# Kernel tuning notes

Measured on AMD Instinct MI355X. Metric: run time of the kernel, lower is better.

## Reference

```python
import jax, jax.numpy as jnp
from jax import lax

D_MODEL = 1024
BATCH = 16
SEQ = 256
DEPTH = 2
DEC_BATCH = 2
DEC_SEQ = 2048

GRID_W = 64
N_EVEN = (DEPTH + 1) // 2
N_ODD = DEPTH // 2
N_DIR = 2
CONV_W = D_MODEL
CONV_TAPS = 3
WKV_W = D_MODEL
WKV_HEAD_DIM = 64
WKV_HEADS = WKV_W // WKV_HEAD_DIM
DECAY_RANK = 64
ICLR_RANK = 64
GN_EPS = 64e-5
GLA_HEADS = 4
GLA_DK_TOTAL = D_MODEL // 2
GLA_DV_TOTAL = D_MODEL
GLA_DK = GLA_DK_TOTAL // GLA_HEADS
GLA_DV = GLA_DV_TOTAL // GLA_HEADS
GLA_GATE_RANK = 16
GLA_GATE_NORM = 16.0
GLA_CHUNK = 64
EVEN_IN = 4 * CONV_W + 4 * WKV_W
ODD_IN = 2 * GLA_DK_TOTAL + 2 * GLA_DV_TOTAL
EVEN_SPLITS = [CONV_W, 2 * CONV_W, 3 * CONV_W, 4 * CONV_W, 4 * CONV_W + WKV_W, 4 * CONV_W + 2 * WKV_W, 4 * CONV_W + 3 * WKV_W]
ODD_SPLITS = [GLA_DK_TOTAL, 2 * GLA_DK_TOTAL, 2 * GLA_DK_TOTAL + GLA_DV_TOTAL]
NORM_EPS = 1e-6


def _rmsnorm(x, g):
    xf = x.astype(jnp.float32)
    y = xf * lax.rsqrt(jnp.mean(xf * xf, axis=-1, keepdims=True) + NORM_EPS)
    return (y * g.astype(jnp.float32)).astype(x.dtype)


def _short_conv(u, w, row_len):
    b, t, ch = u.shape
    ug = u.reshape(b, t // row_len, row_len, ch)
    up = jnp.pad(ug, ((0, 0), (0, 0), (1, 1), (0, 0)))
    y = w[0] * up[:, :, :-2] + w[1] * up[:, :, 1:-1] + w[2] * up[:, :, 2:]
    return y.reshape(b, t, ch)


def _orient(xf, xb):
    return jnp.stack([xf, jnp.flip(xb, axis=1)], axis=0)


def _unorient(o):
    return o[0] + jnp.flip(o[1], axis=1)


def _wkv7_scan(r, w, k, kk, a, v, s0):
    def step(s, inp):
        r_t, w_t, k_t, kk_t, a_t, v_t = inp
        s_kk = jnp.einsum('zbhvk,zbhk->zbhv', s, kk_t)
        s = (s * w_t[..., None, :] - s_kk[..., :, None] * (kk_t * a_t)[..., None, :]
             + v_t[..., :, None] * k_t[..., None, :])
        return s, jnp.einsum('zbhvk,zbhk->zbhv', s, r_t)
    xs = tuple(jnp.moveaxis(z, 2, 0) for z in (r, w, k, kk, a, v))
    s_fin, o = lax.scan(step, s0, xs)
    return jnp.moveaxis(o, 0, 2), s_fin


def _gla_chunk_scan(q, k, v, g, s0):
    z, b, t, h, _ = q.shape
    n = t // GLA_CHUNK

    def chunks(x):
        return x.reshape(z, b, n, GLA_CHUNK, h, x.shape[-1]).transpose(2, 0, 1, 4, 3, 5)

    mask = jnp.tril(jnp.ones((GLA_CHUNK, GLA_CHUNK), dtype=bool))

    def step(s, inp):
        q_c, k_c, v_c, g_c = inp
        bc = jnp.cumsum(g_c, axis=-2)
        b_last = bc[..., -1:, :]
        qe = q_c * jnp.exp(bc)
        ke = k_c * jnp.exp(-bc)
        att = jnp.where(mask, jnp.einsum('zbhid,zbhjd->zbhij', qe, ke), 0.0)
        o = jnp.einsum('zbhij,zbhje->zbhie', att, v_c) + jnp.einsum('zbhid,zbhde->zbhie', qe, s)
        s = (jnp.exp(b_last)[..., 0, :, None] * s
             + jnp.einsum('zbhjd,zbhje->zbhde', k_c * jnp.exp(b_last - bc), v_c))
        return s, o

    s_fin, o = lax.scan(step, s0, (chunks(q), chunks(k), chunks(v), chunks(g)))
    o = o.transpose(1, 2, 0, 4, 3, 5).reshape(z, b, t, h, v.shape[-1])
    return o, s_fin


def _mixer_conv_wkv(h, s0, row_len, w_in, w_out, conv_w, w0, w1, w2, a0, a1, a2,
                    k_k, k_a, r_k, ln_w, ln_b):
    f32 = jnp.float32
    b, t, _ = h.shape
    heads = lambda z: z.reshape(z.shape[:-1] + (WKV_HEADS, WKV_HEAD_DIM))
    u, gb, gc, zc, r, k, v, zw = jnp.split(h @ w_in, EVEN_SPLITS, axis=-1)
    o_conv = jax.nn.silu(zc) * gb * _short_conv(gc * u, conv_w, row_len)
    hf = h.astype(f32)
    w_raw = w0[:, None, None, :] + jnp.einsum('zbtr,zrc->zbtc', jnp.tanh(jnp.einsum('btd,zdr->zbtr', hf, w1)), w2)
    decay = jnp.exp(-jnp.exp(-jax.nn.softplus(-w_raw) - 0.5))
    iclr = jax.nn.sigmoid(a0[:, None, None, :] + jnp.einsum('zbtr,zrc->zbtc', jnp.einsum('btd,zdr->zbtr', hf, a1), a2))
    rf, kf, vf = r.astype(f32), k.astype(f32), v.astype(f32)
    kk = heads(kf * k_k)
    kk = kk / jnp.maximum(jnp.sqrt(jnp.sum(kk * kk, axis=-1, keepdims=True)), 1e-12)
    k_mod = heads(kf[None] * (1.0 + (iclr - 1.0) * k_a))
    decay_h, iclr_h = heads(decay), heads(iclr)
    rh, vh = heads(rf), heads(vf)
    o, s_fin = _wkv7_scan(_orient(rh, rh), _orient(decay_h[0], decay_h[1]), _orient(k_mod[0], k_mod[1]),
                          _orient(kk, kk), _orient(iclr_h[0], iclr_h[1]), _orient(vh, vh), s0.astype(f32))
    o = _unorient(o)
    mu = jnp.mean(o, axis=-1, keepdims=True)
    var = jnp.mean(jnp.square(o - mu), axis=-1, keepdims=True)
    gn = ((o - mu) * lax.rsqrt(var + GN_EPS)).reshape(b, t, WKV_W) * ln_w + ln_b
    bonus = jnp.sum(rh[None] * k_mod * r_k, axis=(0, -1))[..., None] * vh
    o_wkv = (gn + bonus.reshape(b, t, WKV_W)) * jax.nn.silu(zw.astype(f32))
    y = jnp.concatenate([o_conv, o_wkv.astype(h.dtype)], axis=-1) @ w_out
    return y, s_fin


def _mixer_gla(h, s0, w_in, w_out, gk1, gk2, gk_b, g_norm):
    f32 = jnp.float32
    b, t, _ = h.shape
    kh = lambda z: z.reshape(z.shape[:-1] + (GLA_HEADS, GLA_DK))
    vhd = lambda z: z.reshape(z.shape[:-1] + (GLA_HEADS, GLA_DV))
    q, k, v, zg = jnp.split(h @ w_in, ODD_SPLITS, axis=-1)
    hf = h.astype(f32)
    g = jax.nn.log_sigmoid(jnp.einsum('zbtr,zrc->zbtc', jnp.einsum('btd,zdr->zbtr', hf, gk1), gk2)
                           + gk_b[:, None, None, :]) / GLA_GATE_NORM
    g = kh(g)
    qh = kh(q.astype(f32) * GLA_DK ** -0.5)
    khh = kh(k.astype(f32))
    vh = vhd(v.astype(f32))
    o, s_fin = _gla_chunk_scan(_orient(qh, qh), _orient(khh, khh), _orient(vh, vh),
                               _orient(g[0], g[1]), s0.astype(f32))
    o = _unorient(o)
    o = o * lax.rsqrt(jnp.mean(o * o, axis=-1, keepdims=True) + NORM_EPS) * g_norm
    o = o.reshape(b, t, GLA_DV_TOTAL) * jax.nn.silu(zg.astype(f32))
    return o.astype(h.dtype) @ w_out, s_fin


def _trunk(x, cvec, s_wkv, s_gla, row_len, norm_g, ada_w, ada_b, final_g, even, odd):
    f32 = jnp.float32
    new_wkv, new_gla = [], []
    cf = jax.nn.silu(cvec.astype(f32))
    for l in range(DEPTH):
        mod = cf @ ada_w[l].astype(f32) + ada_b[l].astype(f32)
        shift, scale, gate = jnp.split(mod[:, None, :], 3, axis=-1)
        h = (_rmsnorm(x, norm_g[l]).astype(f32) * (1.0 + scale) + shift).astype(x.dtype)
        i = l // 2
        if l % 2 == 0:
            y, s = _mixer_conv_wkv(h, jnp.swapaxes(s_wkv[:, i], 0, 1), row_len, *[p[i] for p in even])
            new_wkv.append(jnp.swapaxes(s, 0, 1))
        else:
            y, s = _mixer_gla(h, jnp.swapaxes(s_gla[:, i], 0, 1), *[p[i] for p in odd])
            new_gla.append(jnp.swapaxes(s, 0, 1))
        x = (x.astype(f32) + gate * y.astype(f32)).astype(x.dtype)
    return _rmsnorm(x, final_g), jnp.stack(new_wkv, axis=1), jnp.stack(new_gla, axis=1)


def setup_inputs(seed: int = 0) -> dict:
    key = jax.random.key(seed)
    ks = iter(jax.random.split(key, 40))
    f32 = jnp.float32
    nrm = lambda shape, s: jax.random.normal(next(ks), shape, f32) * s
    D = D_MODEL
    return {
        'x_prompt': nrm((BATCH, SEQ, D), 1.0),
        'x_sample': nrm((DEC_BATCH, DEC_SEQ, D), 1.0),
        'state_wkv': nrm((DEC_BATCH, N_EVEN, N_DIR, WKV_HEADS, WKV_HEAD_DIM, WKV_HEAD_DIM), 0.3),
        'state_gla': nrm((DEC_BATCH, N_ODD, N_DIR, GLA_HEADS, GLA_DK, GLA_DV), 0.3),
        'c': nrm((DEC_BATCH, D), 1.0),
        'c_ctx': nrm((D,), 1.0),
        'norm_g': 1.0 + nrm((DEPTH, D), 0.02),
        'ada_w': nrm((DEPTH, D, 3 * D), 0.5 * D ** -0.5),
        'ada_b': nrm((DEPTH, 3 * D), 0.01),
        'final_g': 1.0 + nrm((D,), 0.02),
        'e_w_in': nrm((N_EVEN, D, EVEN_IN), D ** -0.5),
        'e_w_out': nrm((N_EVEN, CONV_W + WKV_W, D), (CONV_W + WKV_W) ** -0.5),
        'conv_w': nrm((N_EVEN, CONV_TAPS, CONV_W), 0.5),
        'wkv_w0': jax.random.uniform(next(ks), (N_EVEN, N_DIR, WKV_W), f32, -6.0, 1.0),
        'wkv_w1': nrm((N_EVEN, N_DIR, D, DECAY_RANK), D ** -0.5),
        'wkv_w2': nrm((N_EVEN, N_DIR, DECAY_RANK, WKV_W), 0.1 * DECAY_RANK ** -0.5),
        'wkv_a0': nrm((N_EVEN, N_DIR, WKV_W), 0.5),
        'wkv_a1': nrm((N_EVEN, N_DIR, D, ICLR_RANK), D ** -0.5),
        'wkv_a2': nrm((N_EVEN, N_DIR, ICLR_RANK, WKV_W), 0.1 * ICLR_RANK ** -0.5),
        'wkv_k_k': 0.85 + nrm((N_EVEN, WKV_W), 0.1),
        'wkv_k_a': 1.0 + nrm((N_EVEN, WKV_W), 0.1),
        'wkv_r_k': nrm((N_EVEN, WKV_HEADS, WKV_HEAD_DIM), 0.1),
        'wkv_ln_w': 1.0 + nrm((N_EVEN, WKV_W), 0.02),
        'wkv_ln_b': nrm((N_EVEN, WKV_W), 0.01),
        'o_w_in': nrm((N_ODD, D, ODD_IN), D ** -0.5),
        'o_w_out': nrm((N_ODD, GLA_DV_TOTAL, D), GLA_DV_TOTAL ** -0.5),
        'gla_gk1': nrm((N_ODD, N_DIR, D, GLA_GATE_RANK), D ** -0.5),
        'gla_gk2': nrm((N_ODD, N_DIR, GLA_GATE_RANK, GLA_DK_TOTAL), GLA_GATE_RANK ** -0.5),
        'gla_gk_b': nrm((N_ODD, N_DIR, GLA_DK_TOTAL), 0.5),
        'gla_g_norm': 1.0 + nrm((N_ODD, GLA_DV), 0.02),
    }


def reference(x_prompt, x_sample, state_wkv, state_gla, c, c_ctx, norm_g, ada_w, ada_b, final_g,
              e_w_in, e_w_out, conv_w, wkv_w0, wkv_w1, wkv_w2, wkv_a0, wkv_a1, wkv_a2,
              wkv_k_k, wkv_k_a, wkv_r_k, wkv_ln_w, wkv_ln_b,
              o_w_in, o_w_out, gla_gk1, gla_gk2, gla_gk_b, gla_g_norm):
    even = (e_w_in, e_w_out, conv_w, wkv_w0, wkv_w1, wkv_w2, wkv_a0, wkv_a1, wkv_a2,
            wkv_k_k, wkv_k_a, wkv_r_k, wkv_ln_w, wkv_ln_b)
    odd = (o_w_in, o_w_out, gla_gk1, gla_gk2, gla_gk_b, gla_g_norm)
    n_ctx_req, ctx_len = x_prompt.shape[0], x_prompt.shape[1]
    zero_wkv = jnp.zeros((n_ctx_req,) + state_wkv.shape[1:], jnp.float32)
    zero_gla = jnp.zeros((n_ctx_req,) + state_gla.shape[1:], jnp.float32)
    y_prompt, new_state_wkv, new_state_gla = _trunk(x_prompt, c_ctx[None, :], zero_wkv, zero_gla, ctx_len,
                                                    norm_g, ada_w, ada_b, final_g, even, odd)
    y_sample, _, _ = _trunk(x_sample, c, state_wkv, state_gla, GRID_W,
                            norm_g, ada_w, ada_b, final_g, even, odd)
    return (y_prompt, y_sample, new_state_wkv, new_state_gla)
```

## Files before the change

kernel.hip:

```cpp
#include <hip/hip_runtime.h>
#include <hip/hip_cooperative_groups.h>
#include <cstdio>
namespace cg = cooperative_groups;

#define LAS __attribute__((address_space(3)))
typedef unsigned short bf16_t;
typedef short bf16x8 __attribute__((ext_vector_type(8)));
typedef float f32x4 __attribute__((ext_vector_type(4)));
typedef unsigned u32x4 __attribute__((ext_vector_type(4)));
typedef unsigned u32x2 __attribute__((ext_vector_type(2)));

#ifndef MULTI_LAUNCH
#define MULTI_LAUNCH 0
#endif

constexpr int D = 1024, NTOK = 8192, NPTOK = 4096;
constexpr int N0 = 8448;
constexpr int N1 = 3328;
constexpr int NTHR = 512;
constexpr int LDS_MAIN = 139264;
constexpr int LDS_BYTES = LDS_MAIN + 256;

constexpr size_t MB = 1024 * 1024;
constexpr size_t WS_CTL = 0;
// ... 3 lines not shown
constexpr size_t WS_BT0 = 2 * MB;
constexpr size_t WS_WT0O = WS_BT0 + (size_t)N0 * 1024 * 2;
constexpr size_t WS_BT1 = WS_WT0O + (size_t)1024 * 2048 * 2;
constexpr size_t WS_WT1O = WS_BT1 + (size_t)N1 * 1024 * 2;
constexpr size_t WS_H = WS_WT1O + (size_t)1024 * 1024 * 2;
constexpr size_t WS_OC = WS_H + (size_t)NTOK * 1024 * 2;
constexpr size_t WS_X1 = WS_OC + (size_t)NTOK * 2048 * 2;
constexpr size_t WS_P = WS_X1 + (size_t)NTOK * 1024 * 4;
constexpr size_t WS_P2 = WS_P + 64 * MB;
constexpr size_t WS_END = WS_P + (size_t)NTOK * N0 * 2;

struct Params {
    const float* in[30];
    float* out;
    unsigned char* ws;
    int ph_lo, ph_hi;
};

__device__ __forceinline__ float bf2f(bf16_t h) { return __uint_as_float(((unsigned)h) << 16); }
__device__ __forceinline__ bf16_t f2bf(float f) { unsigned u = __float_as_uint(f); u += 0x7FFFu + ((u >> 16) & 1u); return (bf16_t)(u >> 16); }
__device__ __forceinline__ unsigned pack2(float lo, float hi) { return (unsigned)f2bf(lo) | ((unsigned)f2bf(hi) << 16); }
__device__ __forceinline__ float bflo(unsigned w) { return __uint_as_float(w << 16); }
__device__ __forceinline__ float bfhi(unsigned w) { return __uint_as_float(w & 0xFFFF0000u); }
__device__ __forceinline__ float silu(float x) { return x / (1.f + __expf(-x)); }
__device__ __forceinline__ float wave_sum(float v) {
#pragma unroll
    for (int m = 32; m >= 1; m >>= 1) v += __shfl_xor(v, m, 64);
    return v;
}

typedef float f32x2_t __attribute__((ext_vector_type(2)));
typedef __bf16 bf16x2_t __attribute__((ext_vector_type(2)));
__device__ __forceinline__ unsigned pk2(float lo, float hi) { const f32x2_t v = {lo, hi}; return __builtin_bit_cast(unsigned, __builtin_convertvector(v, bf16x2_t)); }
__device__ __forceinline__ bf16_t f2bf_hw(float f) { return __builtin_bit_cast(bf16_t, (__bf16)f); }

__device__ __forceinline__ void lds_barrier() { asm volatile("s_waitcnt lgkmcnt(0)" ::: "memory"); __builtin_amdgcn_s_barrier(); asm volatile("" ::: "memory"); }

namespace pg8 {
constexpr int BM = 256, BK = 64, HALF = 128, HTB = HALF * BK * 2, NXCD = 8, WGM = 8;
__device__ __forceinline__ int lds_byte(int r, int c) { const int st = (r >> 4) * 2 + (c >> 5), rr = r & 15, cc = c & 31, ob = rr * 64 + cc * 2; return st * 1024 + (ob ^ (((ob >> 9) & 1) << 5)); }
__device__ __forceinline__ void stage_rc(int b, int& R, int& C) { const int st = b / 1024, sb = b % 1024, swz = sb ^ (((sb >> 9) & 1) << 5); R = (st >> 1) * 16 + swz / 64; C = (st & 1) * 32 + (swz % 64) / 2; }
__device__ __forceinline__ int perm32(int rho) { const int n = rho >> 4, i = rho & 15; return 8 * (i >> 2) + 4 * n + (i & 3); }

struct Unit { int pm, pn, ks; };
struct Gemm { const bf16_t* A; const bf16_t* Bt; int M, N, K, ld, KS; };

struct Order {
// ... 189 lines not shown
      if (it < NT) tjob_load(jc, cur);
      for (; it < NT; it += gridDim.x) {
          const int c4 = (tid & 31) * 4;
#pragma unroll
          for (int i = 0; i < 4; ++i) { const int kk = (tid >> 5) + 16 * i; tile[kk * 129 + c4] = cur[i][0]; tile[kk * 129 + c4 + 1] = cur[i][1]; tile[kk * 129 + c4 + 2] = cur[i][2]; tile[kk * 129 + c4 + 3] = cur[i][3]; }
          const int itn = it + gridDim.x;
          const TJob jn = tjob_of(p, itn < NT ? itn : 0);
          if (itn < NT) tjob_load(jn, nxt);
          __syncthreads();
#pragma unroll
          for (int q = 0; q < 2; ++q) { const int idx = tid + q * NTHR; const int nn = idx >> 3, k8 = (idx & 7) * 8;
              if (jc.n0 + nn < jc.N) { u32x4 o; o.x = pk2(tile[(k8 + 0) * 129 + nn], tile[(k8 + 1) * 129 + nn]); o.y = pk2(tile[(k8 + 2) * 129 + nn], tile[(k8 + 3) * 129 + nn]);
                  o.z = pk2(tile[(k8 + 4) * 129 + nn], tile[(k8 + 5) * 129 + nn]); o.w = pk2(tile[(k8 + 6) * 129 + nn], tile[(k8 + 7) * 129 + nn]);
                  *(u32x4*)(jc.dst + (size_t)(jc.drow0 + jc.n0 + nn) * jc.lddst + jc.k0 + k8) = o; } }
          __syncthreads();
          jc = jn;
#pragma unroll
          for (int i = 0; i < 4; ++i) cur[i] = nxt[i];
      } }
    { u32x4* z = (u32x4*)(BT1 + (size_t)3104 * 1024); const int n = 224 * 1024 * 2 / 16;
      for (int i = blockIdx.x * NTHR + tid; i < n; i += gridDim.x * NTHR) z[i] = (u32x4){0u, 0u, 0u, 0u}; }
}

__device__ void phase_h(const Params& p, int layer) {
    const int tid = threadIdx.x, wave = tid >> 6, lane = tid & 63;
    unsigned char* ws = p.ws;
    const float* MOD = (const float*)(ws + WS_MOD);
    bf16_t* H = (bf16_t*)(ws + WS_H);
    float* X1 = (float*)(ws + WS_X1);
    const float* Y = (const float*)(ws + WS_P);
    for (int tok = blockIdx.x * 8 + wave; tok < NTOK; tok += gridDim.x * 8) {
        const float* xr = tok < NPTOK ? p.in[0] + (size_t)tok * D : p.in[1] + (size_t)(tok - NPTOK) * D;
        const int cond = tok < NPTOK ? 0 : 1 + ((tok - NPTOK) >> 11);
        f32x4 xv[4]; float ss = 0.f;
#pragma unroll
        for (int i = 0; i < 4; ++i) { const int idx = i * 256 + lane * 4; xv[i] = *(const f32x4*)(xr + idx);
            if (layer == 1) { const f32x4 ya = *(const f32x4*)(Y + (size_t)tok * D + idx), yb = *(const f32x4*)(Y + (size_t)NTOK * D + (size_t)tok * D + idx);
                const f32x4 gt = *(const f32x4*)(MOD + (0 * 3 + cond) * 3072 + 2048 + idx);
                xv[i] = xv[i] + gt * (ya + yb); *(f32x4*)(X1 + (size_t)tok * D + idx) = xv[i]; }
            ss += xv[i][0] * xv[i][0] + xv[i][1] * xv[i][1] + xv[i][2] * xv[i][2] + xv[i][3] * xv[i][3]; }
        ss = wave_sum(ss);
        const float rstd = rsqrtf(ss * (1.f / 1024.f) + 1e-6f);
#pragma unroll
        for (int i = 0; i < 4; ++i) { const int idx = i * 256 + lane * 4;
            const f32x4 g = *(const f32x4*)(p.in[6] + layer * D + idx);
            const f32x4 sh = *(const f32x4*)(MOD + (layer * 3 + cond) * 3072 + idx), sc = *(const f32x4*)(MOD + (layer * 3 + cond) * 3072 + 1024 + idx);
            f32x4 h;
#pragma unroll
            for (int j = 0; j < 4; ++j) h[j] = xv[i][j] * rstd * g[j] * (1.f + sc[j]) + sh[j];
            u32x2 w; w.x = pack2(h[0], h[1]); w.y = pack2(h[2], h[3]);
            *(u32x2*)(H + (size_t)tok * D + idx) = w; }
    }
}

__device__ __forceinline__ f32x4 mma_nt(const bf16_t* A, int lda, const bf16_t* B, int ldb, int K, f32x4 acc, int fr, int fq) {
    for (int k0 = 0; k0 < K; k0 += 32) {
        const bf16x8 a = *(const bf16x8*)(A + fr * lda + k0 + fq * 8);
        const bf16x8 b = *(const bf16x8*)(B + fr * ldb + k0 + fq * 8);
        acc = __builtin_amdgcn_mfma_f32_16x16x32_bf16(a, b, acc, 0, 0, 0);
    }
    return acc;
}
__device__ __forceinline__ bf16x8 pack8(float a0, float a1, float a2, float a3, float a4, float a5, float a6, float a7) {
    u32x4 w; w.x = pack2(a0, a1); w.y = pack2(a2, a3); w.z = pack2(a4, a5); w.w = pack2(a6, a7);
    return __builtin_bit_cast(bf16x8, w);
}
__device__ __forceinline__ float dpp_add(float v, float o) { return v + o; }
__device__ __forceinline__ float wave_sum_fast(float v) {
    v += __int_as_float(__builtin_amdgcn_update_dpp(0, __float_as_int(v), 0xB1, 0xF, 0xF, true));
    v += __int_as_float(__builtin_amdgcn_update_dpp(0, __float_as_int(v), 0x4E, 0xF, 0xF, true));
    v += __int_as_float(__builtin_amdgcn_update_dpp(0, __float_as_int(v), 0x141, 0xF, 0xF, true));
    v += __int_as_float(__builtin_amdgcn_update_dpp(0, __float_as_int(v), 0x140, 0xF, 0xF, true));
    v += __shfl_xor(v, 16, 64); v += __shfl_xor(v, 32, 64);
    return v;
}
__device__ __forceinline__ float fast_tanh(float x) { const float e = __expf(2.f * x); return 1.f - 2.f * __builtin_amdgcn_rcpf(1.f + e); }
__device__ __forceinline__ bf16x8 pack8h(float a0, float a1, float a2, float a3, float a4, float a5, float a6, float a7) {
    u32x4 w; w.x = pk2(a0, a1); w.y = pk2(a2, a3); w.z = pk2(a4, a5); w.w = pk2(a6, a7);
    return __builtin_bit_cast(bf16x8, w);
}

__device__ void wkv_unit(const Params& p, int u, float* ldsf) {
    const int tid0 = threadIdx.x, lane0 = tid0 & 63, w = __builtin_amdgcn_readfirstlane(tid0 >> 6), fr0 = lane0 & 15, fq0 = lane0 >> 4;
    unsigned char* ws = p.ws;
    unsigned char* lds = (unsigned char*)ldsf;
    const bf16_t* P = (const bf16_t*)(ws + WS_P);
    bf16_t* OD = (bf16_t*)(ws + WS_X1);
    float* BON = (float*)(ws + WS_BON);
    int z, b, hd, sgm, seqT, tok0; bool sample; const int T = 256;
    if (u < 512) { sample = true; z = u >> 8; b = (u >> 7) & 1; hd = (u >> 3) & 15; sgm = u & 7; seqT = 2048; tok0 = NPTOK + b * 2048; }
    else { const int q = u - 512; sample = false; z = q >> 8; b = (q >> 4) & 15; hd = q & 15; sgm = 0; seqT = 256; tok0 = b * 256; }
    const int qbase = sgm * 256;
    bf16_t* RHO = (bf16_t*)(ws + WS_H);
    float* GH = (float*)(ws + WS_BT0);
    bf16_t* TLW = (bf16_t*)(lds + 0);
    bf16_t* TLA = (bf16_t*)(lds + 9216);
    float* HT = (float*)(lds + 18432);
    bf16_t* KTr = (bf16_t*)(lds + 20480);
    bf16_t* BTr = (bf16_t*)(lds + 29696);
// ... 41 lines not shown
        for (int h = 0; h < 2; ++h) { const int idx = tid + h * NTHR; const int tau = idx >> 4, sg = idx & 15;
            u32x4 o = tlraw[h];
            if (sg < 8) { o.x = pk2(fast_tanh(bflo(o.x)), fast_tanh(bfhi(o.x))); o.y = pk2(fast_tanh(bflo(o.y)), fast_tanh(bfhi(o.y)));
                          o.z = pk2(fast_tanh(bflo(o.z)), fast_tanh(bfhi(o.z))); o.w = pk2(fast_tanh(bflo(o.w)), fast_tanh(bfhi(o.w))); }
            *(u32x4*)((sg < 8 ? TLW : TLA) + tau * 72 + (sg & 7) * 8) = o; }
#pragma unroll
        for (int h = 0; h < 3; ++h) *(u32x4*)(RKV + h * 4096 + (tid >> 3) * 64 + (tid & 7) * 8) = rkvraw[h];
        lds_barrier();
        if (tb + 64 < T) WKV_LOAD_RAW(tb + 64);
        { const bf16_t* TL = (w >> 2) ? TLA : TLW; float* WAo = WA + (w >> 2) * 64 * 68;
#pragma unroll
          for (int mt = 0; mt < 4; ++mt) { f32x4 acc = (f32x4){0.f, 0.f, 0.f, 0.f};
#pragma unroll
            for (int ks = 0; ks < 2; ++ks) { const bf16x8 a = *(const bf16x8*)(TL + (mt * 16 + fr) * 72 + ks * 32 + fq * 8);
                acc = __builtin_amdgcn_mfma_f32_16x16x32_bf16(a, bw[ks], acc, 0, 0, 0); }
#pragma unroll
            for (int jj = 0; jj < 4; ++jj) WAo[(mt * 16 + fq * 4 + jj) * 68 + (w & 3) * 16 + fr] = acc[jj]; } }
        lds_barrier();
        float kkv[8], kmv[8], bv[8], lwv[8], cum[8], rr[8];
        { float run = 0.f;
#pragma unroll
          for (int i = 0; i < 8; ++i) { const int tau = w * 8 + i; const int t = z ? (seqT - 1 - (qbase + tb + tau)) : (qbase + tb + tau); const int tokg = tok0 + t;
            const float wr_ = w0c + WA[tau * 68 + c], ap = a0c + WA[64 * 68 + tau * 68 + c];
            const float nx = -wr_; const float sp = fmaxf(nx, 0.f) + __logf(1.f + __expf(-fabsf(nx)));
            const float lw = -__expf(-sp - 0.5f);
            const float iclr = __builtin_amdgcn_rcpf(1.f + __expf(-ap));
            const float kxi = bf2f(RKV[4096 + tau * 64 + c]); rr[i] = bf2f(RKV[tau * 64 + c]);
            const float kkraw = kxi * kkc;
            const float ssq = wave_sum_fast(kkraw * kkraw);
            const float kk = kkraw * __builtin_amdgcn_rsqf(fmaxf(ssq, 1e-24f));
            const float kmod = kxi * (1.f + (iclr - 1.f) * kac);
            const float bon = wave_sum_fast(rr[i] * kmod * rkc);
            if (lane == 0) BON[((size_t)z * NTOK + tokg) * 16 + hd] = bon;
            run += lw;
            kkv[i] = kk; kmv[i] = kmod; bv[i] = kk * iclr; lwv[i] = lw; cum[i] = run; }
          HT[w * 64 + c] = run; }
        lds_barrier();
        { const float off = (w & 1) ? HT[(w - 1) * 64 + c] : 0.f; const int cn = w >> 1;
#pragma unroll
          for (int i = 0; i < 8; ++i) { const int tau = w * 8 + i; const int j = (w & 1) * 8 + i;
            const float cm = cum[i] + off;
            const float Pj = __expf(cm), ipj = __expf(-cm), pm1 = __expf(cm - lwv[i]);
            const unsigned kb2 = pk2(-bv[i] * ipj, kmv[i] * ipj);
            KTr[tau * 72 + pcol] = (bf16_t)(kb2 >> 16); BTr[tau * 72 + pcol] = f2bf_hw(bv[i] * ipj);
            const unsigned kr2 = pk2(kkv[i] * pm1, rr[i] * Pj);
            KKH[tau * 72 + pcol] = (bf16_t)(kr2 & 0xFFFFu); RH[tau * 72 + pcol] = (bf16_t)(kr2 >> 16);
            const int sU = (j >> 2) * 8 + (j & 3);
            KBm[(cn * 64 + c) * 40 + sU] = (bf16_t)(kb2 & 0xFFFFu); KBm[(cn * 64 + c) * 40 + sU + 4] = (bf16_t)(kb2 >> 16);
            if (j == 15) PC[cn * 64 + c] = Pj; } }
        lds_barrier();
#pragma unroll
        for (int q2 = 0; q2 < 2; ++q2) { const int id = w * 2 + q2; const int cn = id >> 2, which = id & 3;
          const bf16_t* Am = ((which & 1) ? KTr : BTr) + cn * 16 * 72; const bf16_t* Bm = ((which & 2) ? RH : KKH) + cn * 16 * 72;
          const f32x4 acc = mma_nt(Am, 72, Bm, 72, 64, (f32x4){0.f, 0.f, 0.f, 0.f}, fr, fq);
          f32x4 o;
#pragma unroll
          for (int jj = 0; jj < 4; ++jj) { const int i = fq * 4 + jj, j = fr; const bool keep = (which & 2) ? (i <= j) : (i < j); o[jj] = keep ? acc[jj] : 0.f; }
          *(f32x4*)(MM + (cn * 4 + which) * 256 + fr * 16 + fq * 4) = o; }
        lds_barrier();
        if (w == 0) { const int cn = lane >> 4, col = lane & 15;
            const float* MbT = MM + (cn * 4 + 0) * 256; const float* MkT = MM + (cn * 4 + 1) * 256;
            float Tc[16], A1[16];
#pragma unroll
            for (int i = 0; i < 16; ++i) { Tc[i] = (i == col) ? 1.f : 0.f; A1[i] = 0.f; }
#pragma unroll
            for (int l = 15; l >= 1; --l) {
                const float tl_ = Tc[l];
#pragma unroll
                for (int v4 = 0; v4 < 4; ++v4) if (v4 * 4 < l) { const f32x4 mb = *(const f32x4*)(MbT + l * 16 + v4 * 4), mk = *(const f32x4*)(MkT + l * 16 + v4 * 4);
#pragma unroll
                    for (int e = 0; e < 4; ++e) if (v4 * 4 + e < l) { Tc[v4 * 4 + e] -= mb[e] * tl_; A1[v4 * 4 + e] += mk[e] * tl_; } }
                asm volatile("" ::: "memory");
            }
            bf16_t* tao = TA + (cn * 16 + col) * 40;
#pragma unroll
            for (int g4 = 0; g4 < 4; ++g4) { u32x4 o; o.x = pk2(Tc[g4 * 4], Tc[g4 * 4 + 1]); o.y = pk2(Tc[g4 * 4 + 2], Tc[g4 * 4 + 3]); o.z = pk2(A1[g4 * 4], A1[g4 * 4 + 1]); o.w = pk2(A1[g4 * 4 + 2], A1[g4 * 4 + 3]);
                *(u32x4*)(tao + g4 * 8) = o; } }
        else if (w <= 4) { const int cn = w - 1, j = lane & 15, ig = lane >> 4;
            const f32x4 nb = *(const f32x4*)(MM + (cn * 4 + 2) * 256 + j * 16 + ig * 4), nk = *(const f32x4*)(MM + (cn * 4 + 3) * 256 + j * 16 + ig * 4);
            u32x4 o; o.x = pk2(-nb[0], -nb[1]); o.y = pk2(-nb[2], -nb[3]); o.z = pk2(nk[0], nk[1]); o.w = pk2(nk[2], nk[3]);
            *(u32x4*)(NA + (cn * 16 + j) * 40 + ig * 8) = o; }
        lds_barrier();
        if (w < 4 || sample) {
            const int vb = w & 3;
#pragma unroll 1
            for (int cn = 0; cn < 4; ++cn) {
                bf16x8 sb[2];
#pragma unroll
                for (int ks = 0; ks < 2; ++ks) sb[ks] = pack8h(Sacc[2 * ks][0], Sacc[2 * ks][1], Sacc[2 * ks][2], Sacc[2 * ks][3], Sacc[2 * ks + 1][0], Sacc[2 * ks + 1][1], Sacc[2 * ks + 1][2], Sacc[2 * ks + 1][3]);
                f32x4 U0 = (f32x4){0.f, 0.f, 0.f, 0.f}, O = (f32x4){0.f, 0.f, 0.f, 0.f};
#pragma unroll
                for (int ks = 0; ks < 2; ++ks) { const bf16x8 a = *(const bf16x8*)(KKH + (cn * 16 + fr) * 72 + ks * 32 + fq * 8);
                    U0 = __builtin_amdgcn_mfma_f32_16x16x32_bf16(a, sb[ks], U0, 0, 0, 0);
                    const bf16x8 ar = *(const bf16x8*)(RH + (cn * 16 + fr) * 72 + ks * 32 + fq * 8);
                    O = __builtin_amdgcn_mfma_f32_16x16x32_bf16(ar, sb[ks], O, 0, 0, 0); }
                float vf[4];
#pragma unroll
                for (int e = 0; e < 4; ++e) vf[e] = (w < 4) ? bf2f(VS[(cn * 16 + fq * 4 + e) * 64 + vb * 16 + fr]) : 0.f;
                const bf16x8 bU0 = pack8h(U0[0], U0[1], U0[2], U0[3], vf[0], vf[1], vf[2], vf[3]);
                const bf16x8 ta = *(const bf16x8*)(TA + (cn * 16 + fr) * 40 + fq * 8);
                const f32x4 U = __builtin_amdgcn_mfma_f32_16x16x32_bf16(ta, bU0, (f32x4){0.f, 0.f, 0.f, 0.f}, 0, 0, 0);
// ... 179 lines not shown
    bf16_t* ATT = VT + 256 * 72;
    float* G = (float*)(ATT + 64 * 72);
    float* L1G = G + 64 * 132;
    float* GK2 = L1G + 1024;
    for (int i = tid; i < 1024; i += NTHR) { const int t = i >> 4, r = i & 15; L1G[i] = bf2f(P1[(size_t)(tok0 + t) * N1 + 3072 + z * 16 + r]); }
    for (int i = tid; i < 2048; i += NTHR) { const int r = i >> 7, d = i & 127; GK2[i] = p.in[27][(size_t)(z * 16 + r) * 512 + hd * 128 + d]; }
#pragma unroll
    for (int ps = 0; ps < 4; ++ps) { const int t = lane, e8 = (ps * 8 + w) * 8;
        const u32x4 v8 = *(const u32x4*)(P1 + (size_t)(tok0 + t) * N1 + 1024 + hd * 256 + e8);
        VT[(e8 + 0) * 72 + t] = (bf16_t)(v8.x & 0xFFFF); VT[(e8 + 1) * 72 + t] = (bf16_t)(v8.x >> 16); VT[(e8 + 2) * 72 + t] = (bf16_t)(v8.y & 0xFFFF); VT[(e8 + 3) * 72 + t] = (bf16_t)(v8.y >> 16);
        VT[(e8 + 4) * 72 + t] = (bf16_t)(v8.z & 0xFFFF); VT[(e8 + 5) * 72 + t] = (bf16_t)(v8.z >> 16); VT[(e8 + 6) * 72 + t] = (bf16_t)(v8.w & 0xFFFF); VT[(e8 + 7) * 72 + t] = (bf16_t)(v8.w >> 16); }
    const int d = tid & 127, tq = tid >> 7;
    const float gbias = p.in[28][z * 512 + hd * 128 + d];
    bf16_t qraw[16], kraw[16];
#pragma unroll
    for (int i = 0; i < 16; ++i) { const size_t row = (size_t)(tok0 + tq * 16 + i) * N1; qraw[i] = P1[row + hd * 128 + d]; kraw[i] = P1[row + 512 + hd * 128 + d]; }
    __syncthreads();
    { float run = 0.f;
#pragma unroll 4
      for (int i = 0; i < 16; ++i) { const int t = z ? (tq * 16 + 15 - i) : (tq * 16 + i);
        float x = gbias;
#pragma unroll
        for (int r = 0; r < 16; ++r) x += L1G[t * 16 + r] * GK2[r * 128 + d];
        const float ls = fminf(x, 0.f) - __logf(1.f + __expf(-fabsf(x)));
        run += ls * (1.f / 16.f);
        G[t * 132 + d] = run; } }
    __syncthreads();
    { const int lastr = z ? 0 : 15;
      const float t0 = G[(0 + lastr) * 132 + d], t1 = G[(16 + lastr) * 132 + d], t2 = G[(32 + lastr) * 132 + d], t3 = G[(48 + lastr) * 132 + d];
      const float blast = t0 + t1 + t2 + t3;
      float off;
      if (z == 0) off = tq == 0 ? 0.f : (tq == 1 ? t0 : (tq == 2 ? t0 + t1 : t0 + t1 + t2));
      else off = tq == 3 ? 0.f : (tq == 2 ? t3 : (tq == 1 ? t3 + t2 : t3 + t2 + t1));
      if (tq == 0) EBLg[(size_t)(z * 128 + c) * 512 + hd * 128 + d] = __expf(blast);
      unsigned kdp[8];
#pragma unroll
      for (int i = 0; i < 16; ++i) { const int t = tq * 16 + i;
        const float bc = G[t * 132 + d] + off;
        const float q = bf2f(qraw[i]) * 0.08838834764831845f, k = bf2f(kraw[i]);
        const bf16_t qe = f2bf(q * __expf(bc));
        QE[t * 136 + d] = qe; KE[t * 136 + d] = f2bf(k * __expf(-bc));
        const unsigned kd = (unsigned)f2bf(k * __expf(blast - bc));
        if (i & 1) kdp[i >> 1] |= kd << 16; else kdp[i >> 1] = kd; }
      bf16_t* kdst = KDTg + ((size_t)(((z * 128 + c) * 4 + hd) * 128 + d)) * 64 + tq * 16;
      *(u32x4*)kdst = (u32x4){kdp[0], kdp[1], kdp[2], kdp[3]}; *(u32x4*)(kdst + 8) = (u32x4){kdp[4], kdp[5], kdp[6], kdp[7]}; }
    __syncthreads();
#pragma unroll
    for (int q2 = 0; q2 < 2; ++q2) { const int idx = q2 * NTHR + tid; const int t = idx >> 4, d8 = (idx & 15) * 8;
        *(u32x4*)(QEg + ((size_t)z * NTOK + tok0 + t) * 512 + hd * 128 + d8) = *(const u32x4*)(QE + t * 136 + d8); }
    if (z == 0) {
#pragma unroll
        for (int q4 = 0; q4 < 4; ++q4) { const int idx = q4 * NTHR + tid; const int e = idx >> 3, t8 = (idx & 7) * 8;
            *(u32x4*)(VTg + ((size_t)((c * 4 + hd) * 256 + e)) * 64 + t8) = *(const u32x4*)(VT + e * 72 + t8); } }
#pragma unroll
    for (int q2 = 0; q2 < 2; ++q2) { const int tA = 2 * w + q2, ia = tA >> 2, ja = tA & 3;
        f32x4 a4 = (f32x4){0.f, 0.f, 0.f, 0.f};
        if (z ? (ja >= ia) : (ja <= ia)) a4 = mma_nt(QE + ia * 16 * 136, 136, KE + ja * 16 * 136, 136, 128, a4, fr, fq);
#pragma unroll
        for (int jj = 0; jj < 4; ++jj) { const int i = ia * 16 + fq * 4 + jj, j = ja * 16 + fr; const bool keep = z ? (j >= i) : (j <= i); ATT[i * 72 + j] = f2bf(keep ? a4[jj] : 0.f); } }
    __syncthreads();
    { bf16_t* ATTg = (bf16_t*)(ws + WS_ATT) + ((size_t)((z * 128 + c) * 4 + hd)) * 4096;
      const int i = tid >> 3, j8 = (tid & 7) * 8;
      *(u32x4*)(ATTg + i * 64 + j8) = *(const u32x4*)(ATT + i * 72 + j8); }
    __syncthreads();
}
// ... 196 lines not shown
            asm volatile("s_waitcnt vmcnt(0)" ::: "memory");
        }
    }
    __syncthreads();
}


constexpr int NPHASE = 14;
__global__ void __launch_bounds__(NTHR, 2) fwd_megakernel(Params p) {
    extern __shared__ __attribute__((aligned(16))) unsigned char smem[];
    float* ldsf = (float*)smem;
    LAS unsigned char* ldsl = (LAS unsigned char*)smem;
    unsigned char* ws = p.ws;
    volatile LAS unsigned* xst = (volatile LAS unsigned*)(ldsl + LDS_MAIN + 16);
    if (threadIdx.x == 0) { xst[0] = 0u; xst[1] = 0u; }
    __syncthreads();
    const XcdBarrier xbar = xcd_barrier_post((unsigned*)(ws + WS_BAR), xst);
    if (p.ph_lo < 0) cg::this_grid().sync();
#ifndef DUP_PHASE
#define DUP_PHASE -1
#endif
#define PHASE(n) if (p.ph_lo <= (n) && (n) < p.ph_hi && ((n) == p.ph_lo || (xcd_barrier(xbar), true))) for (int rep = 0; rep < ((n) == DUP_PHASE ? 2 : 1); ++rep, ((n) == DUP_PHASE ? (xcd_barrier(xbar), 0) : 0))
    PHASE(0) phase_prologue(p, ldsf);
    PHASE(1) phase_h(p, 0);
    PHASE(2) { pg8::Gemm g{(const bf16_t*)(ws + WS_H), (const bf16_t*)(ws + WS_BT0), NTOK, N0, 1024, 1024, 1}; pg8::Order S; S.init(NTOK, N0, 1, gridDim.x, blockIdx.x);
               pg8::EpiBf16 E{(bf16_t*)(ws + WS_P), N0}; pg8::gemm_phase(ldsl, g, S, E); }
    PHASE(3) phase_mix0(p, ldsf, rep);
    PHASE(4) phase_wkv_fix(p, ldsf);
    PHASE(5) phase_wkv_post(p);
    PHASE(6) { pg8::Gemm g{(const bf16_t*)(ws + WS_OC), (const bf16_t*)(ws + WS_WT0O), NTOK, 1024, 1024, 2048, 2}; pg8::Order S; S.init(NTOK, 1024, 2, gridDim.x, blockIdx.x);
               pg8::EpiF32 E{(float*)(ws + WS_P), 1024, (size_t)NTOK * 1024}; pg8::gemm_phase(ldsl, g, S, E); }
    PHASE(7) phase_h(p, 1);
    PHASE(8) { pg8::Gemm g{(const bf16_t*)(ws + WS_H), (const bf16_t*)(ws + WS_BT1), NTOK, N1, 1024, 1024, 1}; pg8::Order S; S.init(NTOK, N1, 1, gridDim.x, blockIdx.x);
               pg8::EpiBf16 E{(bf16_t*)(ws + WS_P), N1}; pg8::gemm_phase(ldsl, g, S, E); }
    PHASE(9) phase_gla_a(p, ldsf);
    PHASE(10) phase_gla_b(p, ldsf, rep);
    PHASE(11) phase_gla_post(p);
    PHASE(12) { pg8::Gemm g{(const bf16_t*)(ws + WS_OC), (const bf16_t*)(ws + WS_WT1O), NTOK, 1024, 512, 1024, 2}; pg8::Order S; S.init(NTOK, 1024, 2, gridDim.x, blockIdx.x);
                pg8::EpiF32 E{(float*)(ws + WS_P2), 1024, (size_t)NTOK * 1024}; pg8::gemm_phase(ldsl, g, S, E); }
    PHASE(13) phase_final(p);
}

extern "C" void kernel_launch(void* const* d_in, const int* in_sizes, int n_in, void* d_out, int out_size, void* d_ws, size_t ws_size, hipStream_t stream) {
    static int grid = 0;
    if (grid == 0) {
        if (n_in != 30 || ws_size < WS_END) { fprintf(stderr, "kernel_launch: unexpected n_in %d / ws_size %zu (need %zu)\n", n_in, ws_size, (size_t)WS_END); grid = -1; return; }
        int dev = 0, cus = 0, per_cu = 0;
        hipGetDevice(&dev);
        hipDeviceGetAttribute(&cus, hipDeviceAttributeMultiprocessorCount, dev);
        hipFuncSetAttribute((const void*)fwd_megakernel, hipFuncAttributeMaxDynamicSharedMemorySize, LDS_BYTES);
        hipOccupancyMaxActiveBlocksPerMultiprocessor(&per_cu, (const void*)fwd_megakernel, NTHR, LDS_BYTES);
        if (per_cu < 1) { fprintf(stderr, "kernel_launch: occupancy query returned %d\n", per_cu); per_cu = 1; }
        grid = cus * per_cu;
        (void)hipGetLastError();
    }
// ... 16 lines not shown
```

Before: 804.5 us.

## Fuse low-rank projection into norm phase, faster exp/log, parallelize triangular inverse

The layer-0 norm phase now stages 32 normalized tokens in LDS and computes the last 256 projection columns with MFMA directly, so the big GEMM phase runs on only 8192 columns. Exp, log and SiLU now use hardware exp2, log and rcp intrinsics. The 16x16 triangular inverse, which one wave used to do serially, is split across four waves using DPP broadcasts, and one wave reduction now ends at lane 63 so no broadcast is needed. The aim is fewer GEMM tiles and less serial work, at the cost of lower transcendental precision and a small, lightly tiled GEMM inside a memory-bound phase.

```diff
diff --git a/kernel.hip b/kernel.hip
--- a/kernel.hip
+++ b/kernel.hip
@@ -49,7 +49,9 @@
 __device__ __forceinline__ unsigned pack2(float lo, float hi) { return (unsigned)f2bf(lo) | ((unsigned)f2bf(hi) << 16); }
 __device__ __forceinline__ float bflo(unsigned w) { return __uint_as_float(w << 16); }
 __device__ __forceinline__ float bfhi(unsigned w) { return __uint_as_float(w & 0xFFFF0000u); }
-__device__ __forceinline__ float silu(float x) { return x / (1.f + __expf(-x)); }
+__device__ __forceinline__ float fexp(float x) { return __builtin_amdgcn_exp2f(x * 1.44269504f); }
+__device__ __forceinline__ float flog(float x) { return __builtin_amdgcn_logf(x) * 0.69314718f; }
+__device__ __forceinline__ float silu(float x) { return x * __builtin_amdgcn_rcpf(1.f + fexp(-x)); }
 __device__ __forceinline__ float wave_sum(float v) {
 #pragma unroll
     for (int m = 32; m >= 1; m >>= 1) v += __shfl_xor(v, m, 64);
@@ -285,34 +287,67 @@
       for (int i = blockIdx.x * NTHR + tid; i < n; i += gridDim.x * NTHR) z[i] = (u32x4){0u, 0u, 0u, 0u}; }
 }
 
-__device__ void phase_h(const Params& p, int layer) {
-    const int tid = threadIdx.x, wave = tid >> 6, lane = tid & 63;
+__device__ void phase_h(const Params& p, int layer, float* ldsf) {
+    const int tid = threadIdx.x, wave = __builtin_amdgcn_readfirstlane(tid >> 6), lane = tid & 63, fr = lane & 15, fq = lane >> 4;
     unsigned char* ws = p.ws;
     const float* MOD = (const float*)(ws + WS_MOD);
     bf16_t* H = (bf16_t*)(ws + WS_H);
     float* X1 = (float*)(ws + WS_X1);
     const float* Y = (const float*)(ws + WS_P);
-    for (int tok = blockIdx.x * 8 + wave; tok < NTOK; tok += gridDim.x * 8) {
-        const float* xr = tok < NPTOK ? p.in[0] + (size_t)tok * D : p.in[1] + (size_t)(tok - NPTOK) * D;
-        const int cond = tok < NPTOK ? 0 : 1 + ((tok - NPTOK) >> 11);
-        f32x4 xv[4]; float ss = 0.f;
-#pragma unroll
-        for (int i = 0; i < 4; ++i) { const int idx = i * 256 + lane * 4; xv[i] = *(const f32x4*)(xr + idx);
-            if (layer == 1) { const f32x4 ya = *(const f32x4*)(Y + (size_t)tok * D + idx), yb = *(const f32x4*)(Y + (size_t)NTOK * D + (size_t)tok * D + idx);
-                const f32x4 gt = *(const f32x4*)(MOD + (0 * 3 + cond) * 3072 + 2048 + idx);
-                xv[i] = xv[i] + gt * (ya + yb); *(f32x4*)(X1 + (size_t)tok * D + idx) = xv[i]; }
-            ss += xv[i][0] * xv[i][0] + xv[i][1] * xv[i][1] + xv[i][2] * xv[i][2] + xv[i][3] * xv[i][3]; }
-        ss = wave_sum(ss);
-        const float rstd = rsqrtf(ss * (1.f / 1024.f) + 1e-6f);
-#pragma unroll
-        for (int i = 0; i < 4; ++i) { const int idx = i * 256 + lane * 4;
-            const f32x4 g = *(const f32x4*)(p.in[6] + layer * D + idx);
-            const f32x4 sh = *(const f32x4*)(MOD + (layer * 3 + cond) * 3072 + idx), sc = *(const f32x4*)(MOD + (layer * 3 + cond) * 3072 + 1024 + idx);
-            f32x4 h;
-#pragma unroll
-            for (int j = 0; j < 4; ++j) h[j] = xv[i][j] * rstd * g[j] * (1.f + sc[j]) + sh[j];
-            u32x2 w; w.x = pack2(h[0], h[1]); w.y = pack2(h[2], h[3]);
-            *(u32x2*)(H + (size_t)tok * D + idx) = w; }
+    bf16_t* HL = (bf16_t*)ldsf;
+    for (int tb = blockIdx.x * 32; tb < NTOK; tb += gridDim.x * 32) {
+#pragma unroll 1
+        for (int q = 0; q < 4; ++q) { const int tl = wave * 4 + q, tok = tb + tl;
+            const float* xr = tok < NPTOK ? p.in[0] + (size_t)tok * D : p.in[1] + (size_t)(tok - NPTOK) * D;
+            const int cond = tok < NPTOK ? 0 : 1 + ((tok - NPTOK) >> 11);
+            f32x4 xv[4]; float ss = 0.f;
+#pragma unroll
+            for (int i = 0; i < 4; ++i) { const int idx = i * 256 + lane * 4; xv[i] = *(const f32x4*)(xr + idx);
+                if (layer == 1) { const f32x4 ya = *(const f32x4*)(Y + (size_t)tok * D + idx), yb = *(const f32x4*)(Y + (size_t)NTOK * D + (size_t)tok * D + idx);
+                    const f32x4 gt = *(const f32x4*)(MOD + (0 * 3 + cond) * 3072 + 2048 + idx);
+                    xv[i] = xv[i] + gt * (ya + yb); *(f32x4*)(X1 + (size_t)tok * D + idx) = xv[i]; }
+                ss += xv[i][0] * xv[i][0] + xv[i][1] * xv[i][1] + xv[i][2] * xv[i][2] + xv[i][3] * xv[i][3]; }
+            ss = wave_sum(ss);
+            const float rstd = rsqrtf(ss * (1.f / 1024.f) + 1e-6f);
+#pragma unroll
+            for (int i = 0; i < 4; ++i) { const int idx = i * 256 + lane * 4;
+                const f32x4 g = *(const f32x4*)(p.in[6] + layer * D + idx);
+                const f32x4 sh = *(const f32x4*)(MOD + (layer * 3 + cond) * 3072 + idx), sc = *(const f32x4*)(MOD + (layer * 3 + cond) * 3072 + 1024 + idx);
+                f32x4 h;
+#pragma unroll
+                for (int j = 0; j < 4; ++j) h[j] = xv[i][j] * rstd * g[j] * (1.f + sc[j]) + sh[j];
+                u32x2 w2; w2.x = pk2(h[0], h[1]); w2.y = pk2(h[2], h[3]);
+                *(u32x2*)(H + (size_t)tok * D + idx) = w2;
+                if (layer == 0) *(u32x2*)(HL + tl * 1032 + idx) = w2; } }
+        if (layer == 0) {
+            __syncthreads();
+            const bf16_t* BL = (const bf16_t*)(ws + WS_BT0) + (size_t)8192 * 1024;
+            bf16_t* P = (bf16_t*)(ws + WS_P);
+            f32x4 acc[2][2];
+#pragma unroll
+            for (int mt = 0; mt < 2; ++mt)
+#pragma unroll
+                for (int n2 = 0; n2 < 2; ++n2) acc[mt][n2] = (f32x4){0.f, 0.f, 0.f, 0.f};
+#pragma unroll 16
+            for (int ks = 0; ks < 32; ++ks) {
+                bf16x8 af[2], bfr[2];
+#pragma unroll
+                for (int mt = 0; mt < 2; ++mt) af[mt] = *(const bf16x8*)(HL + (mt * 16 + fr) * 1032 + ks * 32 + fq * 8);
+#pragma unroll
+                for (int n2 = 0; n2 < 2; ++n2) bfr[n2] = *(const bf16x8*)(BL + (size_t)((wave * 2 + n2) * 16 + fr) * 1024 + ks * 32 + fq * 8);
+#pragma unroll
+                for (int mt = 0; mt < 2; ++mt)
+#pragma unroll
+                    for (int n2 = 0; n2 < 2; ++n2) acc[mt][n2] = __builtin_amdgcn_mfma_f32_16x16x32_bf16(af[mt], bfr[n2], acc[mt][n2], 0, 0, 0);
+            }
+#pragma unroll
+            for (int mt = 0; mt < 2; ++mt)
+#pragma unroll
+                for (int n2 = 0; n2 < 2; ++n2)
+#pragma unroll
+                    for (int jj = 0; jj < 4; ++jj) P[(size_t)(tb + mt * 16 + fq * 4 + jj) * N0 + 8192 + (wave * 2 + n2) * 16 + fr] = f2bf_hw(acc[mt][n2][jj]);
+            __syncthreads();
+        }
     }
 }
 
@@ -337,7 +372,25 @@
     v += __shfl_xor(v, 16, 64); v += __shfl_xor(v, 32, 64);
     return v;
 }
-__device__ __forceinline__ float fast_tanh(float x) { const float e = __expf(2.f * x); return 1.f - 2.f * __builtin_amdgcn_rcpf(1.f + e); }
+__device__ __forceinline__ float wave_sum_dpp(float v) {
+    v += __int_as_float(__builtin_amdgcn_update_dpp(0, __float_as_int(v), 0xB1, 0xF, 0xF, true));
+    v += __int_as_float(__builtin_amdgcn_update_dpp(0, __float_as_int(v), 0x4E, 0xF, 0xF, true));
+    v += __int_as_float(__builtin_amdgcn_update_dpp(0, __float_as_int(v), 0x141, 0xF, 0xF, true));
+    v += __int_as_float(__builtin_amdgcn_update_dpp(0, __float_as_int(v), 0x140, 0xF, 0xF, true));
+    v += __int_as_float(__builtin_amdgcn_update_dpp(0, __float_as_int(v), 0x142, 0xA, 0xF, false));
+    v += __int_as_float(__builtin_amdgcn_update_dpp(0, __float_as_int(v), 0x143, 0xC, 0xF, false));
+    return __int_as_float(__builtin_amdgcn_readlane(__float_as_int(v), 63));
+}
+__device__ __forceinline__ float wave_sum_lane63(float v) {
+    v += __int_as_float(__builtin_amdgcn_update_dpp(0, __float_as_int(v), 0xB1, 0xF, 0xF, true));
+    v += __int_as_float(__builtin_amdgcn_update_dpp(0, __float_as_int(v), 0x4E, 0xF, 0xF, true));
+    v += __int_as_float(__builtin_amdgcn_update_dpp(0, __float_as_int(v), 0x141, 0xF, 0xF, true));
+    v += __int_as_float(__builtin_amdgcn_update_dpp(0, __float_as_int(v), 0x140, 0xF, 0xF, true));
+    v += __int_as_float(__builtin_amdgcn_update_dpp(0, __float_as_int(v), 0x142, 0xA, 0xF, false));
+    v += __int_as_float(__builtin_amdgcn_update_dpp(0, __float_as_int(v), 0x143, 0xC, 0xF, false));
+    return v;
+}
+__device__ __forceinline__ float fast_tanh(float x) { const float e = fexp(2.f * x); return 1.f - 2.f * __builtin_amdgcn_rcpf(1.f + e); }
 __device__ __forceinline__ bf16x8 pack8h(float a0, float a1, float a2, float a3, float a4, float a5, float a6, float a7) {
     u32x4 w; w.x = pk2(a0, a1); w.y = pk2(a2, a3); w.z = pk2(a4, a5); w.w = pk2(a6, a7);
     return __builtin_bit_cast(bf16x8, w);
@@ -425,16 +478,16 @@
 #pragma unroll
           for (int i = 0; i < 8; ++i) { const int tau = w * 8 + i; const int t = z ? (seqT - 1 - (qbase + tb + tau)) : (qbase + tb + tau); const int tokg = tok0 + t;
             const float wr_ = w0c + WA[tau * 68 + c], ap = a0c + WA[64 * 68 + tau * 68 + c];
-            const float nx = -wr_; const float sp = fmaxf(nx, 0.f) + __logf(1.f + __expf(-fabsf(nx)));
-            const float lw = -__expf(-sp - 0.5f);
-            const float iclr = __builtin_amdgcn_rcpf(1.f + __expf(-ap));
+            const float nx = -wr_; const float sp = fmaxf(nx, 0.f) + flog(1.f + fexp(-fabsf(nx)));
+            const float lw = -fexp(-sp - 0.5f);
+            const float iclr = __builtin_amdgcn_rcpf(1.f + fexp(-ap));
             const float kxi = bf2f(RKV[4096 + tau * 64 + c]); rr[i] = bf2f(RKV[tau * 64 + c]);
             const float kkraw = kxi * kkc;
             const float ssq = wave_sum_fast(kkraw * kkraw);
             const float kk = kkraw * __builtin_amdgcn_rsqf(fmaxf(ssq, 1e-24f));
             const float kmod = kxi * (1.f + (iclr - 1.f) * kac);
-            const float bon = wave_sum_fast(rr[i] * kmod * rkc);
-            if (lane == 0) BON[((size_t)z * NTOK + tokg) * 16 + hd] = bon;
+            const float bon = wave_sum_lane63(rr[i] * kmod * rkc);
+            if (lane == 63) BON[((size_t)z * NTOK + tokg) * 16 + hd] = bon;
             run += lw;
             kkv[i] = kk; kmv[i] = kmod; bv[i] = kk * iclr; lwv[i] = lw; cum[i] = run; }
           HT[w * 64 + c] = run; }
@@ -443,7 +496,7 @@
 #pragma unroll
           for (int i = 0; i < 8; ++i) { const int tau = w * 8 + i; const int j = (w & 1) * 8 + i;
             const float cm = cum[i] + off;
-            const float Pj = __expf(cm), ipj = __expf(-cm), pm1 = __expf(cm - lwv[i]);
+            const float Pj = fexp(cm), ipj = fexp(-cm), pm1 = fexp(cm - lwv[i]);
             const unsigned kb2 = pk2(-bv[i] * ipj, kmv[i] * ipj);
             KTr[tau * 72 + pcol] = (bf16_t)(kb2 >> 16); BTr[tau * 72 + pcol] = f2bf_hw(bv[i] * ipj);
             const unsigned kr2 = pk2(kkv[i] * pm1, rr[i] * Pj);
@@ -461,25 +514,23 @@
           for (int jj = 0; jj < 4; ++jj) { const int i = fq * 4 + jj, j = fr; const bool keep = (which & 2) ? (i <= j) : (i < j); o[jj] = keep ? acc[jj] : 0.f; }
           *(f32x4*)(MM + (cn * 4 + which) * 256 + fr * 16 + fq * 4) = o; }
         lds_barrier();
-        if (w == 0) { const int cn = lane >> 4, col = lane & 15;
-            const float* MbT = MM + (cn * 4 + 0) * 256; const float* MkT = MM + (cn * 4 + 1) * 256;
-            float Tc[16], A1[16];
-#pragma unroll
-            for (int i = 0; i < 16; ++i) { Tc[i] = (i == col) ? 1.f : 0.f; A1[i] = 0.f; }
-#pragma unroll
-            for (int l = 15; l >= 1; --l) {
-                const float tl_ = Tc[l];
-#pragma unroll
-                for (int v4 = 0; v4 < 4; ++v4) if (v4 * 4 < l) { const f32x4 mb = *(const f32x4*)(MbT + l * 16 + v4 * 4), mk = *(const f32x4*)(MkT + l * 16 + v4 * 4);
-#pragma unroll
-                    for (int e = 0; e < 4; ++e) if (v4 * 4 + e < l) { Tc[v4 * 4 + e] -= mb[e] * tl_; A1[v4 * 4 + e] += mk[e] * tl_; } }
-                asm volatile("" ::: "memory");
-            }
-            bf16_t* tao = TA + (cn * 16 + col) * 40;
-#pragma unroll
-            for (int g4 = 0; g4 < 4; ++g4) { u32x4 o; o.x = pk2(Tc[g4 * 4], Tc[g4 * 4 + 1]); o.y = pk2(Tc[g4 * 4 + 2], Tc[g4 * 4 + 3]); o.z = pk2(A1[g4 * 4], A1[g4 * 4 + 1]); o.w = pk2(A1[g4 * 4 + 2], A1[g4 * 4 + 3]);
-                *(u32x4*)(tao + g4 * 8) = o; } }
-        else if (w <= 4) { const int cn = w - 1, j = lane & 15, ig = lane >> 4;
+        if (w < 4) { const int cn = w, col = lane >> 2, rg = lane & 3;
+            const float* MbT = MM + (cn * 4 + 0) * 256 + rg * 4; const float* MkT = MM + (cn * 4 + 1) * 256 + rg * 4;
+            float Tc[4], A1[4];
+#pragma unroll
+            for (int e = 0; e < 4; ++e) { Tc[e] = (rg * 4 + e == col) ? 1.f : 0.f; A1[e] = 0.f; }
+#define INV_STEP(l, CTRL) do { const f32x4 mb = *(const f32x4*)(MbT + (l) * 16), mk = *(const f32x4*)(MkT + (l) * 16); \
+                const float tl_ = __int_as_float(__builtin_amdgcn_update_dpp(0, __float_as_int(Tc[(l) & 3]), CTRL, 0xF, 0xF, true)); \
+                Tc[0] -= mb[0] * tl_; Tc[1] -= mb[1] * tl_; Tc[2] -= mb[2] * tl_; Tc[3] -= mb[3] * tl_; \
+                A1[0] += mk[0] * tl_; A1[1] += mk[1] * tl_; A1[2] += mk[2] * tl_; A1[3] += mk[3] * tl_; } while (0)
+            INV_STEP(15, 0xFF); INV_STEP(14, 0xFF); INV_STEP(13, 0xFF); INV_STEP(12, 0xFF);
+            INV_STEP(11, 0xAA); INV_STEP(10, 0xAA); INV_STEP(9, 0xAA); INV_STEP(8, 0xAA);
+            INV_STEP(7, 0x55); INV_STEP(6, 0x55); INV_STEP(5, 0x55); INV_STEP(4, 0x55);
+            INV_STEP(3, 0x00); INV_STEP(2, 0x00); INV_STEP(1, 0x00);
+#undef INV_STEP
+            u32x4 o; o.x = pk2(Tc[0], Tc[1]); o.y = pk2(Tc[2], Tc[3]); o.z = pk2(A1[0], A1[1]); o.w = pk2(A1[2], A1[3]);
+            *(u32x4*)(TA + (cn * 16 + col) * 40 + rg * 8) = o; }
+        else { const int cn = w - 4, j = lane & 15, ig = lane >> 4;
             const f32x4 nb = *(const f32x4*)(MM + (cn * 4 + 2) * 256 + j * 16 + ig * 4), nk = *(const f32x4*)(MM + (cn * 4 + 3) * 256 + j * 16 + ig * 4);
             u32x4 o; o.x = pk2(-nb[0], -nb[1]); o.y = pk2(-nb[2], -nb[3]); o.z = pk2(nk[0], nk[1]); o.w = pk2(nk[2], nk[3]);
             *(u32x4*)(NA + (cn * 16 + j) * 40 + ig * 8) = o; }
@@ -705,7 +756,7 @@
         float x = gbias;
 #pragma unroll
         for (int r = 0; r < 16; ++r) x += L1G[t * 16 + r] * GK2[r * 128 + d];
-        const float ls = fminf(x, 0.f) - __logf(1.f + __expf(-fabsf(x)));
+        const float ls = fminf(x, 0.f) - flog(1.f + fexp(-fabsf(x)));
         run += ls * (1.f / 16.f);
         G[t * 132 + d] = run; } }
     __syncthreads();
@@ -715,15 +766,15 @@
       float off;
       if (z == 0) off = tq == 0 ? 0.f : (tq == 1 ? t0 : (tq == 2 ? t0 + t1 : t0 + t1 + t2));
       else off = tq == 3 ? 0.f : (tq == 2 ? t3 : (tq == 1 ? t3 + t2 : t3 + t2 + t1));
-      if (tq == 0) EBLg[(size_t)(z * 128 + c) * 512 + hd * 128 + d] = __expf(blast);
+      if (tq == 0) EBLg[(size_t)(z * 128 + c) * 512 + hd * 128 + d] = fexp(blast);
       unsigned kdp[8];
 #pragma unroll
       for (int i = 0; i < 16; ++i) { const int t = tq * 16 + i;
         const float bc = G[t * 132 + d] + off;
         const float q = bf2f(qraw[i]) * 0.08838834764831845f, k = bf2f(kraw[i]);
-        const bf16_t qe = f2bf(q * __expf(bc));
-        QE[t * 136 + d] = qe; KE[t * 136 + d] = f2bf(k * __expf(-bc));
-        const unsigned kd = (unsigned)f2bf(k * __expf(blast - bc));
+        const bf16_t qe = f2bf(q * fexp(bc));
+        QE[t * 136 + d] = qe; KE[t * 136 + d] = f2bf(k * fexp(-bc));
+        const unsigned kd = (unsigned)f2bf(k * fexp(blast - bc));
         if (i & 1) kdp[i >> 1] |= kd << 16; else kdp[i >> 1] = kd; }
       bf16_t* kdst = KDTg + ((size_t)(((z * 128 + c) * 4 + hd) * 128 + d)) * 64 + tq * 16;
       *(u32x4*)kdst = (u32x4){kdp[0], kdp[1], kdp[2], kdp[3]}; *(u32x4*)(kdst + 8) = (u32x4){kdp[4], kdp[5], kdp[6], kdp[7]}; }
@@ -966,15 +1017,15 @@
 #endif
 #define PHASE(n) if (p.ph_lo <= (n) && (n) < p.ph_hi && ((n) == p.ph_lo || (xcd_barrier(xbar), true))) for (int rep = 0; rep < ((n) == DUP_PHASE ? 2 : 1); ++rep, ((n) == DUP_PHASE ? (xcd_barrier(xbar), 0) : 0))
     PHASE(0) phase_prologue(p, ldsf);
-    PHASE(1) phase_h(p, 0);
-    PHASE(2) { pg8::Gemm g{(const bf16_t*)(ws + WS_H), (const bf16_t*)(ws + WS_BT0), NTOK, N0, 1024, 1024, 1}; pg8::Order S; S.init(NTOK, N0, 1, gridDim.x, blockIdx.x);
+    PHASE(1) phase_h(p, 0, ldsf);
+    PHASE(2) { pg8::Gemm g{(const bf16_t*)(ws + WS_H), (const bf16_t*)(ws + WS_BT0), NTOK, 8192, 1024, 1024, 1}; pg8::Order S; S.init(NTOK, 8192, 1, gridDim.x, blockIdx.x);
                pg8::EpiBf16 E{(bf16_t*)(ws + WS_P), N0}; pg8::gemm_phase(ldsl, g, S, E); }
     PHASE(3) phase_mix0(p, ldsf, rep);
     PHASE(4) phase_wkv_fix(p, ldsf);
     PHASE(5) phase_wkv_post(p);
     PHASE(6) { pg8::Gemm g{(const bf16_t*)(ws + WS_OC), (const bf16_t*)(ws + WS_WT0O), NTOK, 1024, 1024, 2048, 2}; pg8::Order S; S.init(NTOK, 1024, 2, gridDim.x, blockIdx.x);
                pg8::EpiF32 E{(float*)(ws + WS_P), 1024, (size_t)NTOK * 1024}; pg8::gemm_phase(ldsl, g, S, E); }
-    PHASE(7) phase_h(p, 1);
+    PHASE(7) phase_h(p, 1, ldsf);
     PHASE(8) { pg8::Gemm g{(const bf16_t*)(ws + WS_H), (const bf16_t*)(ws + WS_BT1), NTOK, N1, 1024, 1024, 1}; pg8::Order S; S.init(NTOK, N1, 1, gridDim.x, blockIdx.x);
                pg8::EpiBf16 E{(bf16_t*)(ws + WS_P), N1}; pg8::gemm_phase(ldsl, g, S, E); }
     PHASE(9) phase_gla_a(p, ldsf);
```

Measured after the change: 778.6 us. -3.2%, faster.
